# Kernel optimization log

Hardware: AMD Instinct MI355X
Metric: run time of the kernel (lower is better)

## Reference

```python
"""Hybrid bidirectional encoder trunk (2 layers) with parallel head groups.

Each layer: RMSNorm -> one combined input projection whose columns are split
between a multi-scale centred pooling mixer (4 channel groups, windows 2/4/8/16)
and a bidirectional order-2 Hyena long-convolution mixer -> concatenated
group outputs -> one output projection -> residual; then RMSNorm -> SwiGLU
FFN -> residual. 16 learned meta tokens are prepended before layer 1 and
dropped after the final RMSNorm.

Inputs:  x_prompt (BATCH, SEQ, D_MODEL), x_sample (DEC_BATCH, DEC_SEQ, D_MODEL),
         weights (leading DEPTH axis for per-layer arrays).
Outputs: (y_prompt (BATCH, SEQ, D_MODEL), y_sample (DEC_BATCH, DEC_SEQ, D_MODEL)).
"""
import math
import jax, jax.numpy as jnp
from jax import lax

D_MODEL = 2048
BATCH = 4
SEQ = 4096
DEPTH = 2
DEC_BATCH = 2
DEC_SEQ = 8192

N_META = 16
POOL_WIDTH = D_MODEL // 2
POOL_WINDOWS = (2, 4, 8, 16)
N_POOL_GROUPS = len(POOL_WINDOWS)
POOL_GROUP = POOL_WIDTH // N_POOL_GROUPS
HYENA_WIDTH = D_MODEL - POOL_WIDTH
HYENA_ORDER = 2
N_HYENA_PROJ = HYENA_ORDER + 1
SHORT_CONV = 3
FILTER_EMB = 33
FILTER_BANDS = (FILTER_EMB - 1) // 2
FILTER_WIDTH = 64
N_DIRS = 2
DECAY_TARGET = 1e-2
FAST_DECAY_PCT = 0.3
SLOW_DECAY_PCT = 1.5
IN_WIDTH = POOL_WIDTH + N_HYENA_PROJ * HYENA_WIDTH
FILTER_OUT = HYENA_ORDER * N_DIRS * HYENA_WIDTH
D_FF = -(-8 * D_MODEL // (3 * 256)) * 256
EPS = 1e-6


def rmsnorm(x, g):
    x32 = x.astype(jnp.float32)
    y = x32 * lax.rsqrt(jnp.mean(x32 * x32, axis=-1, keepdims=True) + EPS)
    return (y * g.astype(jnp.float32)).astype(x.dtype)


def pool_mixer(u, pool_w, pool_scale):
    B, L, C = u.shape
    u32 = u.astype(jnp.float32)
    cs = jnp.concatenate([jnp.zeros((B, 1, C), jnp.float32), jnp.cumsum(u32, axis=1)], axis=1)
    pos = jnp.arange(L)
    outs = []
    for g, w in enumerate(POOL_WINDOWS):
        lo = jnp.clip(pos - w // 2, 0, L)
        hi = jnp.clip(pos + w // 2, 0, L)
        csg = cs[..., g * POOL_GROUP:(g + 1) * POOL_GROUP]
        cnt = (hi - lo).astype(jnp.float32)[None, :, None]
        mean = (jnp.take(csg, hi, axis=1) - jnp.take(csg, lo, axis=1)) / cnt
        outs.append(mean - u32[..., g * POOL_GROUP:(g + 1) * POOL_GROUP])
    d = jnp.stack(outs, axis=2)
    y = jnp.einsum('blgc,gcd->blgd', d, pool_w.astype(jnp.float32)).reshape(B, L, C)
    return (y * pool_scale.astype(jnp.float32)).astype(u.dtype)


def short_conv(u, w, b):
    up = jnp.pad(u, ((0, 0), (1, 1), (0, 0)))
    return up[:, :-2] * w[0] + up[:, 1:-1] * w[1] + up[:, 2:] * w[2] + b


def hyena_filters(L, w1, b1, w2, b2, w3, b3, freq, w4):
    f32 = jnp.float32
    n = jnp.arange(L, dtype=f32)
    t = n / (L - 1)
    ang = (2.0 * math.pi / L) * n[:, None] * jnp.linspace(1e-4, FILTER_BANDS - 1, FILTER_BANDS, dtype=f32)[None, :]
    z = jnp.concatenate([t[:, None], jnp.cos(ang), -jnp.sin(ang)], axis=-1)
    fr = freq.astype(f32)
    h = jnp.sin(fr * (z @ w1.astype(f32) + b1.astype(f32)))
    h = jnp.sin(fr * (h @ w2.astype(f32) + b2.astype(f32)))
    h = jnp.sin(fr * (h @ w3.astype(f32) + b3.astype(f32)))
    k = (h @ w4.astype(f32)).reshape(L, HYENA_ORDER, N_DIRS, HYENA_WIDTH)
    deltas = jnp.linspace(math.log(DECAY_TARGET) / SLOW_DECAY_PCT,
                          math.log(DECAY_TARGET) / FAST_DECAY_PCT, HYENA_WIDTH, dtype=f32)
    decay = jnp.exp(-t[:, None] * jnp.abs(deltas)[None, :])
    return k * decay[:, None, None, :]


def long_conv(u, kf, kb, skip):
    B, L, C = u.shape
    u32 = u.astype(jnp.float32)
    kfull = jnp.concatenate([kf, jnp.zeros((1, C), jnp.float32), kb[:0:-1]], axis=0)
    U = jnp.fft.rfft(u32, n=2 * L, axis=1)
    K = jnp.fft.rfft(kfull, n=2 * L, axis=0)
    y = jnp.fft.irfft(U * K[None], n=2 * L, axis=1)[:, :L]
    return (y + u32 * skip.astype(jnp.float32)).astype(u.dtype)


def hyena_mixer(u, conv_w, conv_b, w1, b1, w2, b2, w3, b3, freq, w4, skip):
    L = u.shape[1]
    uc = short_conv(u, conv_w, conv_b)
    v, x1, x2 = jnp.split(uc, N_HYENA_PROJ, axis=-1)
    k = hyena_filters(L, w1, b1, w2, b2, w3, b3, freq, w4)
    z = x1 * long_conv(v, k[:, 0, 0], k[:, 0, 1], skip[0])
    return x2 * long_conv(z, k[:, 1, 0], k[:, 1, 1], skip[1])


def trunk(x, meta_tokens, norm1_g, in_proj, pool_w, pool_scale, hy_conv_w, hy_conv_b,
          flt_w1, flt_b1, flt_w2, flt_b2, flt_w3, flt_b3, flt_freq, flt_w4, hy_skip,
          out_proj, norm2_g, w_gate, w_up, w_down, final_g):
    B = x.shape[0]
    meta = jnp.broadcast_to(meta_tokens[None].astype(x.dtype), (B, N_META, D_MODEL))
    h = jnp.concatenate([meta, x], axis=1)
    for l in range(DEPTH):
        hn = rmsnorm(h, norm1_g[l])
        proj = hn @ in_proj[l]
        a = pool_mixer(proj[..., :POOL_WIDTH], pool_w[l], pool_scale[l])
        b = hyena_mixer(proj[..., POOL_WIDTH:], hy_conv_w[l], hy_conv_b[l],
                        flt_w1[l], flt_b1[l], flt_w2[l], flt_b2[l], flt_w3[l], flt_b3[l],
                        flt_freq[l], flt_w4[l], hy_skip[l])
        h = h + jnp.concatenate([a, b], axis=-1) @ out_proj[l]
        hn = rmsnorm(h, norm2_g[l])
        h = h + (jax.nn.silu(hn @ w_gate[l]) * (hn @ w_up[l])) @ w_down[l]
    return rmsnorm(h, final_g)[:, N_META:]


def setup_inputs(seed: int = 0) -> dict:
    key = jax.random.key(seed)
    ks = jax.random.split(key, 32)
    f32 = jnp.float32
    nrm = lambda k, shape, s: jax.random.normal(k, shape, f32) * s
    return {
        'x_prompt': nrm(ks[0], (BATCH, SEQ, D_MODEL), 1.0),
        'x_sample': nrm(ks[1], (DEC_BATCH, DEC_SEQ, D_MODEL), 1.0),
        'meta_tokens': nrm(ks[2], (N_META, D_MODEL), 1.0),
        'norm1_g': 1.0 + nrm(ks[3], (DEPTH, D_MODEL), 0.02),
        'in_proj': nrm(ks[4], (DEPTH, D_MODEL, IN_WIDTH), D_MODEL ** -0.5),
        'pool_w': nrm(ks[5], (DEPTH, N_POOL_GROUPS, POOL_GROUP, POOL_GROUP), POOL_GROUP ** -0.5),
        'pool_scale': 1.0 + nrm(ks[6], (DEPTH, POOL_WIDTH), 0.02),
        'hy_conv_w': nrm(ks[7], (DEPTH, SHORT_CONV, N_HYENA_PROJ * HYENA_WIDTH), SHORT_CONV ** -0.5),
        'hy_conv_b': nrm(ks[8], (DEPTH, N_HYENA_PROJ * HYENA_WIDTH), 0.02),
        'flt_w1': nrm(ks[9], (DEPTH, FILTER_EMB, FILTER_WIDTH), FILTER_EMB ** -0.5),
        'flt_b1': nrm(ks[10], (DEPTH, FILTER_WIDTH), 0.02),
        'flt_w2': nrm(ks[11], (DEPTH, FILTER_WIDTH, FILTER_WIDTH), FILTER_WIDTH ** -0.5),
        'flt_b2': nrm(ks[12], (DEPTH, FILTER_WIDTH), 0.02),
        'flt_w3': nrm(ks[13], (DEPTH, FILTER_WIDTH, FILTER_WIDTH), FILTER_WIDTH ** -0.5),
        'flt_b3': nrm(ks[14], (DEPTH, FILTER_WIDTH), 0.02),
        'flt_freq': 1.0 + nrm(ks[15], (DEPTH, FILTER_WIDTH), 0.02),
        'flt_w4': nrm(ks[16], (DEPTH, FILTER_WIDTH, FILTER_OUT), 0.05 * FILTER_WIDTH ** -0.5),
        'hy_skip': nrm(ks[17], (DEPTH, HYENA_ORDER, HYENA_WIDTH), 0.1),
        'out_proj': nrm(ks[18], (DEPTH, D_MODEL, D_MODEL), D_MODEL ** -0.5),
        'norm2_g': 1.0 + nrm(ks[19], (DEPTH, D_MODEL), 0.02),
        'w_gate': nrm(ks[20], (DEPTH, D_MODEL, D_FF), D_MODEL ** -0.5),
        'w_up': nrm(ks[21], (DEPTH, D_MODEL, D_FF), D_MODEL ** -0.5),
        'w_down': nrm(ks[22], (DEPTH, D_FF, D_MODEL), D_FF ** -0.5),
        'final_g': 1.0 + nrm(ks[23], (D_MODEL,), 0.02),
    }


def reference(x_prompt, x_sample, meta_tokens, norm1_g, in_proj, pool_w, pool_scale,
              hy_conv_w, hy_conv_b, flt_w1, flt_b1, flt_w2, flt_b2, flt_w3, flt_b3,
              flt_freq, flt_w4, hy_skip, out_proj, norm2_g, w_gate, w_up, w_down, final_g):
    y_prompt = trunk(x_prompt, meta_tokens, norm1_g, in_proj, pool_w, pool_scale, hy_conv_w, hy_conv_b,
                     flt_w1, flt_b1, flt_w2, flt_b2, flt_w3, flt_b3, flt_freq, flt_w4, hy_skip,
                     out_proj, norm2_g, w_gate, w_up, w_down, final_g)
    y_sample = trunk(x_sample, meta_tokens, norm1_g, in_proj, pool_w, pool_scale, hy_conv_w, hy_conv_b,
                     flt_w1, flt_b1, flt_w2, flt_b2, flt_w3, flt_b3, flt_freq, flt_w4, hy_skip,
                     out_proj, norm2_g, w_gate, w_up, w_down, final_g)
    return (y_prompt, y_sample)
```

## Files before the change

### kernel.hip

```cpp
#include <hip/hip_runtime.h>
#include <hip/hip_cooperative_groups.h>
#include <cstdio>
namespace cg = cooperative_groups;

#ifndef PHMASK
#define PHMASK 511
#endif
#ifndef SUB
#define SUB 7
#endif
#ifndef REPMASK
#define REPMASK 0
#endif
#ifndef HYREP
#define HYREP 1
#endif
#ifndef MEGA
#define MEGA 1
#endif

#define LAS __attribute__((address_space(3)))
typedef unsigned short bf16_t;
typedef short bf16x8 __attribute__((ext_vector_type(8)));
typedef float f32x4 __attribute__((ext_vector_type(4)));
typedef float f32x16 __attribute__((ext_vector_type(16)));
typedef unsigned u32x4 __attribute__((ext_vector_type(4)));
typedef unsigned u32x2 __attribute__((ext_vector_type(2)));

constexpr int DM = 2048, TREAL = 32768, TTOK = 32864, TP = 33024, DFF = 5632;
constexpr int NTHREADS = 512;
constexpr int LDS_BYTES = 147456;
constexpr float EPSN = 1e-6f;

constexpr size_t WS_TAIL = 0;
constexpr size_t WS_XA   = WS_TAIL + (size_t)256 * DM * 4;
constexpr size_t WS_WIN  = WS_XA + (size_t)TP * DM * 2;
constexpr size_t WS_WOUT = WS_WIN + (size_t)4096 * DM * 2;
constexpr size_t WS_WGU  = WS_WOUT + (size_t)DM * DM * 2;
constexpr size_t WS_WDN  = WS_WGU + (size_t)2 * DFF * DM * 2;
constexpr size_t WS_H3   = WS_WDN + (size_t)DM * DFF * 2;
constexpr size_t WS_W4T  = WS_H3 + (size_t)(8208 + 4112) * 64 * 4;
constexpr size_t WS_BIG  = WS_W4T + (size_t)4096 * 64 * 4;
constexpr size_t WS_P    = WS_BIG;
constexpr size_t WS_UT   = WS_P + (size_t)TP * 1024 * 2;
constexpr size_t WS_GFS  = WS_UT + (size_t)3072 * TP * 2;
constexpr size_t WS_GFP  = WS_GFS + (size_t)2048 * 16416 * 2;
constexpr size_t WS_HID  = WS_BIG;
constexpr size_t WS_BAR  = WS_BIG + (size_t)TP * DFF * 2;
constexpr size_t WS_END  = WS_BAR + 16384;
static_assert(WS_GFP + (size_t)2048 * 8224 * 2 <= WS_BAR, "big region");

struct Params {
    const float* in[24];
    float* out;
    unsigned char* ws;
};
typedef const __attribute__((address_space(4))) unsigned long long* kseg_t;
struct DP {
    kseg_t ks; int tid, bid, nb;
    __device__ __forceinline__ const float* in_(int k) const { return (const float*)ks[k]; }
    __device__ __forceinline__ float* out_() const { return (float*)ks[24]; }
    __device__ __forceinline__ unsigned char* ws_() const { return (unsigned char*)ks[25]; }
};

__device__ __forceinline__ unsigned cvt_pk_bf16(float lo, float hi) { unsigned r; asm volatile("v_cvt_pk_bf16_f32 %0, %1, %2" : "=v"(r) : "v"(lo), "v"(hi)); return r; }
__device__ __forceinline__ bf16_t f2bf(float f) { return (bf16_t)(cvt_pk_bf16(f, 0.f) & 0xffffu); }
__device__ __forceinline__ float bf2f(unsigned v) { return __uint_as_float(v << 16); }
__device__ __forceinline__ float bflo(unsigned w) { return __uint_as_float(w << 16); }
__device__ __forceinline__ float bfhi(unsigned w) { return __uint_as_float(w & 0xffff0000u); }
__device__ __forceinline__ float wave_sum(float v) {
#pragma unroll
    for (int o = 32; o >= 1; o >>= 1) v += __shfl_xor(v, o);
    return v;
}
__device__ __forceinline__ int seq_rbase(int sq) { return sq < 4 ? sq * 4096 : 16384 + (sq - 4) * 8192; }
__device__ __forceinline__ int seq_row(int sq, int p) { return p < 16 ? TREAL + 16 * sq + p : seq_rbase(sq) + p - 16; }

namespace pg8 {
constexpr int BM = 256, BK = 64, HALF = 128, HTB = HALF * BK * 2, STAGE_BYTES = 8 * HTB, NXCD = 8, WGM = 8;
__device__ __forceinline__ int lds_byte(int r, int c) { const int st = (r >> 4) * 2 + (c >> 5), rr = r & 15, cc = c & 31, ob = rr * 64 + cc * 2; return st * 1024 + (ob ^ (((ob >> 9) & 1) << 5)); }
__device__ __forceinline__ void stage_rc(int b, int& R, int& C) { const int st = b / 1024, sb = b % 1024, swz = sb ^ (((sb >> 9) & 1) << 5); R = (st >> 1) * 16 + swz / 64; C = (st & 1) * 32 + (swz % 64) / 2; }
__device__ __forceinline__ int perm32(int rho) { const int n = rho >> 4, i = rho & 15; return 8 * (i >> 2) + 4 * n + (i & 3); }

struct Unit { const char* a; const char* b; int pm, pn, prob; };
struct Prob { const bf16_t* A; const bf16_t* Bt; int nM, nN; };
struct Sched2 {
    const bf16_t* A0; const bf16_t* B0; const bf16_t* A1; const bf16_t* B1; int nM0, nN0, nM1, nN1, nwg0, nwg1; int K, ld, G, c;
    __device__ __forceinline__ void init(const Prob& p0, const Prob& p1, int K_, int G_, int c_) { A0 = p0.A; B0 = p0.Bt; A1 = p1.A; B1 = p1.Bt; nM0 = p0.nM; nN0 = p0.nN; nM1 = p1.nM; nN1 = p1.nN;
        nwg0 = nM0 * nN0; nwg1 = nM1 * nN1; K = K_; ld = K_; G = G_; c = c_; }
    __device__ __forceinline__ bool next(int i, Unit& u) const {
        long L = (long)i * G + c; int q = 0;
        if (L >= nwg0) { L -= nwg0; q = 1; if (L >= nwg1) return false; }
        const int nM = q ? nM1 : nM0, nN = q ? nN1 : nN0, nw = q ? nwg1 : nwg0;
        int wgid = (int)L; { const int qq = nw / NXCD, r = nw % NXCD, xcd = wgid % NXCD, off = wgid / NXCD; wgid = (xcd < r ? xcd * (qq + 1) : r * (qq + 1) + (xcd - r) * qq) + off; }
// ... 136 lines not shown
            const char* a3 = a2 + kstep; const char* b3 = b2 + kstep;
            PG8_LDB(B0, 0, 0); PG8_SCHED; PG8_LDA(At, 0, 0); PG8_STAGE(PG8_SA(1, 1), a1 + hstep, voffA);
            PG8_WAIT_L(8); PG8_BAR; PG8_WAIT_L(0); PG8_MMA(0, 0, At, B0); PG8_BAR; PG8_SCHED;
            PG8_LDB(B1, 0, 1); PG8_STAGE(PG8_SB(0, 0), b2, voffB);
            PG8_BAR; PG8_WAIT_L(0); PG8_MMA(0, 1, At, B1); PG8_BAR;
            PG8_LDA(At, 0, 1); PG8_STAGE(PG8_SA(0, 0), a2, voffA);
            PG8_BAR; PG8_WAIT_L(0); PG8_MMA(1, 0, At, B0); PG8_BAR; PG8_SCHED;
            PG8_STAGE(PG8_SB(0, 1), b2 + hstep, voffB);
            PG8_WAIT_V(6); PG8_BAR; PG8_MMA(1, 1, At, B1); PG8_BAR;
            PG8_LDB(B0, 1, 0); PG8_SCHED; PG8_LDA(At, 1, 0); PG8_STAGE(PG8_SA(0, 1), a2 + hstep, voffA);
            PG8_WAIT_L(8); PG8_BAR; PG8_WAIT_L(0); PG8_MMA(0, 0, At, B0); PG8_BAR; PG8_SCHED;
            PG8_LDB(B1, 1, 1); PG8_STAGE(PG8_SB(1, 0), b3, voffB);
            PG8_BAR; PG8_WAIT_L(0); PG8_MMA(0, 1, At, B1); PG8_BAR;
            PG8_LDA(At, 1, 1); PG8_STAGE(PG8_SA(1, 0), a3, voffA);
            PG8_BAR; PG8_WAIT_L(0); PG8_MMA(1, 0, At, B0); PG8_BAR; PG8_SCHED;
            PG8_STAGE(PG8_SB(1, 1), b3 + hstep, voffB);
            PG8_WAIT_V(6); PG8_BAR; PG8_MMA(1, 1, At, B1); PG8_BAR;
        }
        E(acc, cur, wr, wc, fr, fq);
        if (!has_next) break;
#pragma unroll
        for (int a = 0; a < 2; ++a)
#pragma unroll
            for (int b = 0; b < 2; ++b)
#pragma unroll
                for (int m = 0; m < 4; ++m)
#pragma unroll
                    for (int n = 0; n < 2; ++n) acc[a][b][m][n] = (f32x4){0.f, 0.f, 0.f, 0.f};
        cur = nxt; cA = nA; cB = nB; ++ui;
    }
    PG8_WAIT_V(0);
    if (wr == 0) PG8_BAR;
    PG8_BAR;
#undef PG8_SA
#undef PG8_SB
#undef PG8_STAGE
#undef PG8_LDA
#undef PG8_LDB
#undef PG8_MMA
#undef PG8_WAIT_V
#undef PG8_WAIT_L
#undef PG8_BAR
#undef PG8_SCHED
}
}

__device__ __forceinline__ void norm_rows(const DP& p, int mode, const float* gain) {
    const int lane = p.tid & 63, gw = p.bid * 8 + (p.tid >> 6), nw = p.nb * 8;
    float* tail = (float*)(p.ws_() + WS_TAIL); bf16_t* hn = (bf16_t*)(p.ws_() + WS_XA);
    const int nrows = (mode == 2) ? TREAL : TP;
    f32x4 g[8];
#pragma unroll
    for (int j = 0; j < 8; ++j) g[j] = *(const f32x4*)(gain + 4 * (lane + 64 * j));
    for (int r = gw; r < nrows; r += nw) {
        if (r >= TTOK) {
#pragma unroll
            for (int j = 0; j < 8; ++j) { *(u32x2*)(hn + (size_t)r * DM + 4 * (lane + 64 * j)) = (u32x2){0u, 0u};
                if (mode == 0) *(f32x4*)(tail + (size_t)(r - TREAL) * DM + 4 * (lane + 64 * j)) = (f32x4){0.f, 0.f, 0.f, 0.f}; }
            continue;
        }
        float* hrow = (r < TREAL) ? p.out_() + (size_t)r * DM : tail + (size_t)(r - TREAL) * DM;
        const float* src = hrow;
        if (mode == 0) src = (r < 16384) ? p.in_(0) + (size_t)r * DM : (r < TREAL) ? p.in_(1) + (size_t)(r - 16384) * DM : p.in_(2) + (size_t)((r - TREAL) & 15) * DM;
        f32x4 v[8]; float ss = 0.f;
#pragma unroll
        for (int j = 0; j < 8; ++j) { v[j] = *(const f32x4*)(src + 4 * (lane + 64 * j)); ss += v[j][0] * v[j][0] + v[j][1] * v[j][1] + v[j][2] * v[j][2] + v[j][3] * v[j][3]; }
        ss = wave_sum(ss);
        const float rstd = 1.0f / sqrtf(ss * (1.0f / DM) + EPSN);
#pragma unroll
        for (int j = 0; j < 8; ++j) {
            const f32x4 o = v[j] * rstd * g[j];
            if (mode == 0) *(f32x4*)(hrow + 4 * (lane + 64 * j)) = v[j];
            if (mode == 2) *(f32x4*)(hrow + 4 * (lane + 64 * j)) = o;
            else { u32x2 w; w.x = cvt_pk_bf16(o[0], o[1]); w.y = cvt_pk_bf16(o[2], o[3]); *(u32x2*)(hn + (size_t)r * DM + 4 * (lane + 64 * j)) = w; }
        }
    }
}

__device__ __forceinline__ void transpose_cvt(const DP& p, LAS unsigned char* lds, const float* src, int K, int N, bf16_t* dst, int ldd, int koff, int mode) {
    LAS float* tile = (LAS float*)lds;
    const int tid = p.tid, nkt = K / 64, nnt = N / 64, ntile = nkt * nnt;
    for (int t0 = p.bid * 4; t0 < ntile; t0 += p.nb * 4) {
        f32x4 v[4][2];
#pragma unroll
        for (int u = 0; u < 4; ++u) { const int t = (t0 + u < ntile) ? t0 + u : ntile - 1; const int k0 = (t / nnt) * 64, n0 = (t % nnt) * 64;
#pragma unroll
            for (int it = 0; it < 2; ++it) { const int e = tid + it * 512, kk = e >> 4, n4 = e & 15; v[u][it] = *(const f32x4*)(src + (size_t)(k0 + kk) * N + n0 + 4 * n4); } }
#pragma unroll
        for (int u = 0; u < 4; ++u)
#pragma unroll
            for (int it = 0; it < 2; ++it) { const int e = tid + it * 512, kk = e >> 4, n4 = e & 15; LAS float* tp = tile + u * 4160 + kk * 65 + 4 * n4;
                tp[0] = v[u][it][0]; tp[1] = v[u][it][1]; tp[2] = v[u][it][2]; tp[3] = v[u][it][3]; }
        __syncthreads();
#pragma unroll
        for (int u = 0; u < 4; ++u) if (t0 + u < ntile) { const int t = t0 + u, k0 = (t / nnt) * 64, n0 = (t % nnt) * 64;
            const int nn = tid >> 3, k8 = tid & 7; float f[8];
#pragma unroll
            for (int j = 0; j < 8; ++j) f[j] = tile[u * 4160 + (8 * k8 + j) * 65 + nn];
            const int n = n0 + nn; const int drow = (mode == 0) ? n : ((n >> 7) * 256 + (n & 127) + (mode == 2 ? 128 : 0));
            u32x4 w; w.x = cvt_pk_bf16(f[0], f[1]); w.y = cvt_pk_bf16(f[2], f[3]); w.z = cvt_pk_bf16(f[4], f[5]); w.w = cvt_pk_bf16(f[6], f[7]);
            *(u32x4*)(dst + (size_t)drow * ldd + koff + k0 + 8 * k8) = w; }
        __syncthreads();
    }
}
__device__ __forceinline__ void fold_pool(const DP& p, const float* pw, const float* sc, const float* wo, bf16_t* dst) {
    const int tid = p.tid;
    for (int it = p.bid; it < 512; it += p.nb) {
        const int g = it >> 7, c8 = (it >> 2) & 31, n = (it & 3) * 512 + tid;
        float acc[8];
#pragma unroll
        for (int e = 0; e < 8; ++e) acc[e] = 0.f;
        const float* pwr = pw + (size_t)(g * 256 + c8 * 8) * 256;
        for (int d = 0; d < 256; ++d) {
            const float wv = wo[(size_t)(g * 256 + d) * DM + n] * sc[g * 256 + d];
#pragma unroll
            for (int e = 0; e < 8; ++e) acc[e] += pwr[e * 256 + d] * wv;
        }
        u32x4 w; w.x = cvt_pk_bf16(acc[0], acc[1]); w.y = cvt_pk_bf16(acc[2], acc[3]); w.z = cvt_pk_bf16(acc[4], acc[5]); w.w = cvt_pk_bf16(acc[6], acc[7]);
        *(u32x4*)(dst + (size_t)n * DM + g * 256 + c8 * 8) = w;
    }
}
__device__ __forceinline__ void prep_weights(const DP& p, LAS unsigned char* lds, int l) {
    transpose_cvt(p, lds, p.in_(4) + (size_t)l * DM * 4096, DM, 4096, (bf16_t*)(p.ws_() + WS_WIN), DM, 0, 0);
    transpose_cvt(p, lds, p.in_(18) + (size_t)l * DM * DM + (size_t)1024 * DM, 1024, DM, (bf16_t*)(p.ws_() + WS_WOUT), DM, 1024, 0);
    transpose_cvt(p, lds, p.in_(20) + (size_t)l * DM * DFF, DM, DFF, (bf16_t*)(p.ws_() + WS_WGU), DM, 0, 1);
    transpose_cvt(p, lds, p.in_(21) + (size_t)l * DM * DFF, DM, DFF, (bf16_t*)(p.ws_() + WS_WGU), DM, 0, 2);
    transpose_cvt(p, lds, p.in_(22) + (size_t)l * DFF * DM, DFF, DM, (bf16_t*)(p.ws_() + WS_WDN), DFF, 0, 0);
    fold_pool(p, p.in_(5) + (size_t)l * 4 * 256 * 256, p.in_(6) + (size_t)l * 1024, p.in_(18) + (size_t)l * DM * DM, (bf16_t*)(p.ws_() + WS_WOUT));
    { const float* w4 = p.in_(16) + (size_t)l * 64 * 4096; float* w4t = (float*)(p.ws_() + WS_W4T);
      for (int i = p.bid * NTHREADS + p.tid; i < 4096 * 64; i += p.nb * NTHREADS) w4t[i] = w4[(size_t)(i & 63) * 4096 + (i >> 6)]; }
}

__device__ __forceinline__ void mlp_layer(LAS float* hl, int lane, int nin, const float* w, const float* b, const float* fr) {
    float acc[64];
#pragma unroll
    for (int j = 0; j < 64; ++j) acc[j] = b[j];
#pragma unroll 1
    for (int i = 0; i < nin; ++i) {
        const float hv = hl[i * 64 + lane];
#pragma unroll
        for (int j = 0; j < 64; ++j) acc[j] += hv * w[i * 64 + j];
    }
#pragma unroll
    for (int j = 0; j < 64; ++j) hl[j * 64 + lane] = __sinf(fr[j] * acc[j]);
}
__device__ __forceinline__ void filter_h3(const DP& p, LAS unsigned char* lds, int l) {
    const int lane = p.tid & 63, wv = __builtin_amdgcn_readfirstlane(p.tid >> 6), gw = __builtin_amdgcn_readfirstlane(p.bid * 8 + (p.tid >> 6)), nw = p.nb * 8;
    const float* w1 = p.in_(9) + (size_t)l * 33 * 64; const float* b1 = p.in_(10) + l * 64;
    const float* w2 = p.in_(11) + (size_t)l * 64 * 64; const float* b2 = p.in_(12) + l * 64;
    const float* w3 = p.in_(13) + (size_t)l * 64 * 64; const float* b3 = p.in_(14) + l * 64;
    const float* fr = p.in_(15) + l * 64;
    float* h3 = (float*)(p.ws_() + WS_H3);
    LAS float* hl = (LAS float*)lds + wv * 4096;
    for (int item = gw; item < 129 + 65; item += nw) {
        const int tr = item < 129 ? 1 : 0, tile = tr ? item : item - 129, L = tr ? 8208 : 4112;
        const int n = tile * 64 + lane; const bool valid = n < L;
        const float nf = (float)n, t = nf / (float)(L - 1);
        hl[lane] = t;
#pragma unroll
        for (int b = 0; b < 16; ++b) { const float band = 1e-4f + (float)b * ((15.0f - 1e-4f) / 15.0f);
            const float ang = (6.283185307179586f / (float)L) * nf * band; hl[(1 + b) * 64 + lane] = __cosf(ang); hl[(17 + b) * 64 + lane] = -__sinf(ang); }
        mlp_layer(hl, lane, 33, w1, b1, fr);
        mlp_layer(hl, lane, 64, w2, b2, fr);
        mlp_layer(hl, lane, 64, w3, b3, fr);
        if (valid) { float* o = h3 + (size_t)((tr ? 0 : 8208) + n) * 64;
#pragma unroll
            for (int j = 0; j < 16; ++j) *(f32x4*)(o + 4 * j) = (f32x4){hl[(4 * j) * 64 + lane], hl[(4 * j + 1) * 64 + lane], hl[(4 * j + 2) * 64 + lane], hl[(4 * j + 3) * 64 + lane]}; }
    }
}
__device__ __forceinline__ bf16x8 cvt8(const f32x4 a, const f32x4 b) { u32x4 o; o.x = cvt_pk_bf16(a[0], a[1]); o.y = cvt_pk_bf16(a[2], a[3]); o.z = cvt_pk_bf16(b[0], b[1]); o.w = cvt_pk_bf16(b[2], b[3]); return __builtin_bit_cast(bf16x8, o); }
__device__ __forceinline__ void filter_gen(const DP& p, LAS unsigned char* lds, int l) {
    const int skipb = (p.nb == 256) ? 16 : 0;
    if (p.bid < skipb) return;
    const int lane = p.tid & 63, wv = __builtin_amdgcn_readfirstlane(p.tid >> 6), gw = __builtin_amdgcn_readfirstlane((p.bid - skipb) * 8 + (p.tid >> 6)), nw = (p.nb - skipb) * 8;
    const float* w4t = (const float*)(p.ws_() + WS_W4T); const float* h3 = (const float*)(p.ws_() + WS_H3);
    const float* skip = p.in_(17) + (size_t)l * 2 * 1024;
    LAS bf16_t* S = (LAS bf16_t*)(lds + wv * 8448);
    const int col = lane & 31, hh = lane >> 5;
    constexpr int NS = 2 * 65 * 8, NPI = 2 * 33 * 8;
    for (int item = gw; item < NS + NPI; item += nw) {
        const int tr = item < NS ? 1 : 0, it2 = tr ? item : item - NS;
        const int L = tr ? 8208 : 4112, GL = 2 * L;
        const int part = it2 & 7, bd = it2 >> 3, dir = bd & 1, b = bd >> 1, o = part >> 2, ct0 = (part & 3) * 8;
        const int nbase = 128 * b + dir;
        const float invL1 = 1.0f / (float)(L - 1);
        bf16x8 A[4][4];
#pragma unroll
        for (int r = 0; r < 4; ++r) {
            int n = nbase + 32 * r + col; n = n < L ? n : L - 1;
            const float* hr = h3 + (size_t)((tr ? 0 : 8208) + n) * 64 + 8 * hh;
#pragma unroll
            for (int s4 = 0; s4 < 4; ++s4) A[r][s4] = cvt8(*(const f32x4*)(hr + 16 * s4), *(const f32x4*)(hr + 16 * s4 + 4));
        }
        bf16_t* gbase = (bf16_t*)(p.ws_() + (tr ? WS_GFS : WS_GFP)) + (size_t)o * 1024 * GL;
        const int ebase = dir ? L + 128 * b : L - 128 * b - 128;
#pragma unroll 1
        for (int ct = 0; ct < 8; ++ct) {
            const int c = (ct0 + ct) * 32 + col;
            const float* wr = w4t + (size_t)(o * 2048 + dir * 1024 + c) * 64 + 8 * hh;
            bf16x8 Bf[4];
#pragma unroll
            for (int s4 = 0; s4 < 4; ++s4) Bf[s4] = cvt8(*(const f32x4*)(wr + 16 * s4), *(const f32x4*)(wr + 16 * s4 + 4));
            const float d0 = -3.0701134573253946f, d1 = -15.350567286626973f;
            const float kc = -fabsf(d0 + (float)c * ((d1 - d0) / 1023.0f)) * 1.4426950408889634f;
            const float sk = skip[o * 1024 + c];
#pragma unroll
            for (int r = 0; r < 4; ++r) {
                f32x16 acc;
#pragma unroll
                for (int i = 0; i < 16; ++i) acc[i] = 0.f;
#pragma unroll
                for (int s4 = 0; s4 < 4; ++s4) acc = __builtin_amdgcn_mfma_f32_32x32x16_bf16(A[r][s4], Bf[s4], acc, 0, 0, 0);
#pragma unroll
                for (int q = 0; q < 4; ++q) {
                    const int nl0 = 32 * r + 8 * q + 4 * hh;
                    float v[4];
#pragma unroll
                    for (int e = 0; e < 4; ++e) { const int n = nbase + nl0 + e; const float t = (float)n * invL1;
                        v[e] = acc[4 * q + e] * __builtin_amdgcn_exp2f(t * kc); }
                    if (r == 0 && q == 0) v[0] += (nbase + nl0 == 0 && dir == 0) ? sk : 0.f;
                    u32x2 w;
                    if (dir) { w.x = cvt_pk_bf16(v[0], v[1]); w.y = cvt_pk_bf16(v[2], v[3]); *(LAS u32x2*)(S + col * 132 + nl0) = w; }
                    else     { w.x = cvt_pk_bf16(v[3], v[2]); w.y = cvt_pk_bf16(v[1], v[0]); *(LAS u32x2*)(S + col * 132 + 124 - nl0) = w; }
                }
            }
#pragma unroll
            for (int u = 0; u < 8; ++u) {
                const int id = u * 64 + lane, colr = id >> 4, k = id & 15;
                const u32x2 lo = *(const LAS u32x2*)(S + colr * 132 + 8 * k), hi = *(const LAS u32x2*)(S + colr * 132 + 8 * k + 4);
                const int e0 = ebase + 8 * k;
                if ((unsigned)e0 <= (unsigned)(GL - 8)) *(u32x4*)(gbase + (size_t)((ct0 + ct) * 32 + colr) * GL + e0) = (u32x4){lo.x, lo.y, hi.x, hi.y};
            }
        }
    }
}

__device__ __forceinline__ void pool_acc(float (&s)[8], const u32x4 v, float sg) {
    s[0] += sg * bflo(v.x); s[1] += sg * bfhi(v.x); s[2] += sg * bflo(v.y); s[3] += sg * bfhi(v.y); s[4] += sg * bflo(v.z); s[5] += sg * bfhi(v.z); s[6] += sg * bflo(v.w); s[7] += sg * bfhi(v.w);
}
__device__ __forceinline__ void pool_window(const DP& p) {
    const bf16_t* P = (const bf16_t*)(p.ws_() + WS_P); bf16_t* mix = (bf16_t*)(p.ws_() + WS_XA);
    const int total = (4 * 257 + 2 * 513) * 128;
    for (int idx = p.bid * NTHREADS + p.tid; idx < total; idx += p.nb * NTHREADS) {
        const int run = idx >> 7, c8 = idx & 127;
        int sq, r, L;
        if (run < 4 * 257) { sq = run / 257; r = run - sq * 257; L = 4112; } else { const int r2 = run - 4 * 257; sq = 4 + r2 / 513; r = r2 - (sq - 4) * 513; L = 8208; }
        const int hw = 1 << (c8 >> 5), p0 = 16 * r;
        const bf16_t* Pc = P + 8 * c8;
        float s[8];
#pragma unroll
        for (int e = 0; e < 8; ++e) s[e] = 0.f;
        { const int lo = p0 - hw < 0 ? 0 : p0 - hw, hi = p0 + hw > L ? L : p0 + hw;
          for (int q = lo; q < hi; ++q) pool_acc(s, *(const u32x4*)(Pc + (size_t)seq_row(sq, q) * 1024), 1.0f); }
#pragma unroll 4
        for (int i = 0; i < 16; ++i) {
            const int pp = p0 + i;
            const int lo = pp - hw < 0 ? 0 : pp - hw, hi = pp + hw > L ? L : pp + hw;
            const float inv = 1.0f / (float)(hi - lo);
            const int row = seq_row(sq, pp);
            const u32x4 v = *(const u32x4*)(Pc + (size_t)row * 1024);
            u32x4 w;
            w.x = cvt_pk_bf16(s[0] * inv - bflo(v.x), s[1] * inv - bfhi(v.x)); w.y = cvt_pk_bf16(s[2] * inv - bflo(v.y), s[3] * inv - bfhi(v.y));
            w.z = cvt_pk_bf16(s[4] * inv - bflo(v.z), s[5] * inv - bfhi(v.z)); w.w = cvt_pk_bf16(s[6] * inv - bflo(v.w), s[7] * inv - bfhi(v.w));
            *(u32x4*)(mix + (size_t)row * DM + 8 * c8) = w;
            if (pp + hw < L) pool_acc(s, *(const u32x4*)(Pc + (size_t)seq_row(sq, pp + hw) * 1024), 1.0f);
            if (pp - hw >= 0) pool_acc(s, *(const u32x4*)(Pc + (size_t)seq_row(sq, pp - hw) * 1024), -1.0f);
        }
    }
}

constexpr int HYH_U = 0, HYH_FB = 35840, HYH_ZB = HYH_FB + 33280, HYH_RED = HYH_ZB + 512, HYH_SIZE = HYH_RED + 1024;
static_assert(2 * HYH_SIZE <= LDS_BYTES, "hyena LDS");
constexpr int FPAD = 176;
template <int TR> struct HG;
template <> struct HG<1> { static constexpr int L = 8208, B = 2, NSB = 16, BSE = 8720, NIN = 513, SQ0 = 4; };
template <> struct HG<0> { static constexpr int L = 4112, B = 4, NSB = 8,  BSE = 4416, NIN = 257, SQ0 = 0; };
__device__ __forceinline__ int uphys(int q) { return q + 8 * (q >> 7); }

struct ARaw { u32x2 w01, w23, w45; };
__device__ __forceinline__ ARaw hy_raw_a(const LAS unsigned char* p8) { ARaw r; r.w01 = *(const LAS u32x2*)p8; r.w23 = *(const LAS u32x2*)(p8 + 8); r.w45 = *(const LAS u32x2*)(p8 + 16); return r; }
__device__ __forceinline__ bf16x8 hy_fin_a(const ARaw& r, bool dsel, unsigned bsh) {
    const unsigned s0 = dsel ? r.w01.y : r.w01.x, s1 = dsel ? r.w23.x : r.w01.y, s2 = dsel ? r.w23.y : r.w23.x, s3 = dsel ? r.w45.x : r.w23.y, s4 = dsel ? r.w45.y : r.w45.x;
    u32x4 o; o.x = __builtin_amdgcn_alignbit(s1, s0, bsh); o.y = __builtin_amdgcn_alignbit(s2, s1, bsh); o.z = __builtin_amdgcn_alignbit(s3, s2, bsh); o.w = __builtin_amdgcn_alignbit(s4, s3, bsh);
    return __builtin_bit_cast(bf16x8, o);
}
template <int TR>
__device__ __forceinline__ void hy_conv(LAS unsigned char* hl, int wq, int lane, f32x16 (&acc)[4]) {
    typedef HG<TR> G;
    const LAS unsigned char* Ub = hl + HYH_U; const LAS unsigned char* FBb = hl + HYH_FB;
    asm volatile("" : "+v"(lane));
    const int n = lane & 31, h = lane >> 5;
    const int sbi = n % G::NSB, beta = n / G::NSB, sb0 = wq * G::NSB;
    const int abase = FPAD + (G::L - 1) - n + 8 * h;
    const int ab2 = 2 * abase, ab8 = ab2 & ~7; const bool dsel = (ab2 & 4) != 0; const unsigned bsh = (ab2 & 2) ? 16u : 0u;
    constexpr int KS = (G::L - 16) / 16 + 8 * (G::NSB - 1) + 1, NIT = (KS + 1) / 2, NOUT = (NIT + 3) / 4;
    const int dlo = 128 * sb0 - (G::L - 16);
    constexpr int MMAX = (G::L - 16) / 128;
#pragma unroll
    for (int r = 0; r < 4; ++r)
#pragma unroll
        for (int i = 0; i < 16; ++i) acc[r][i] = 0.f;
    bf16x8 qe[4], qo[4];
#pragma unroll
    for (int r = 0; r < 4; ++r) { qe[r] = hy_fin_a(hy_raw_a(FBb + (ab8 - 2 * (dlo + 32 * r))), dsel, bsh); qo[r] = hy_fin_a(hy_raw_a(FBb + (ab8 - 2 * (dlo + 16 + 32 * r))), dsel, bsh); }
    const int ub2 = 2 * (beta * G::BSE + 8 * h);
    int M = sbi + MMAX;
    const LAS unsigned char* zb = hl + HYH_ZB + 256;
#define HY_PB(MM, first) ({ const bool v_ = (first) ? ((unsigned)(MM) <= (unsigned)MMAX) : ((unsigned)((MM) - 1) < (unsigned)MMAX); v_ ? (Ub + ub2 + 272 * (MM)) : zb; })
    const LAS unsigned char* pb0 = HY_PB(M, true); const LAS unsigned char* pb1 = HY_PB(M, false);
    bf16x8 be = *(const LAS bf16x8*)pb0, bo = *(const LAS bf16x8*)(pb1 - 2 * (16 + 8));
    unsigned pa = (unsigned)(size_t)(FBb + (ab8 - 2 * (dlo + 128))) - 320u;
#define HY_DSR64(dst, addr, off)  asm volatile("ds_read_b64 %0, %1 offset:%2"  : "=v"(dst) : "v"(addr), "n"(off))
#define HY_DSR128(dst, addr, off) asm volatile("ds_read_b128 %0, %1 offset:%2" : "=v"(dst) : "v"(addr), "n"(off))
#pragma unroll 1
    for (int I = 0; I < NOUT; ++I) {
        const LAS unsigned char* pn0 = HY_PB(M - 1, true); const LAS unsigned char* pn1 = HY_PB(M - 1, false);
        const unsigned b1a = (unsigned)(size_t)pb1 - 256u, n0a = (unsigned)(size_t)pn0, n1a = (unsigned)(size_t)pn1 - 256u;
#pragma unroll
        for (int j = 0; j < 4; ++j) {
            ARaw ra, rb; bf16x8 nbe, nbo;
// ... 201 lines not shown
    for (;;) {
        sum = 0u; cnt = 0u; mine = 0u;
#pragma unroll
        for (unsigned j = 0; j < 16; ++j) { const unsigned c = xb_ld(&bar[XB_XCNT(j)]); sum += c; cnt += (c > 0u) ? 1u : 0u; mine = (j == x) ? c : mine; }
        if (sum == G) break;
        __builtin_amdgcn_s_sleep(1);
        if ((++sp & 255u) == 0u) { if (xb_ld(&bar[XB_TMO])) break; if (sp > XB_SPIN_CAP) { atomicAdd(&bar[XB_TMO], 1u); break; } }
    }
    nloc = mine > 0u ? mine : 1u; nx = cnt > 0u ? cnt : 1u;
}
__device__ __forceinline__ void xcd_barrier(unsigned* bar, unsigned x, volatile LAS unsigned* st, unsigned G, int tid) {
    asm volatile("s_waitcnt vmcnt(0)" ::: "memory");
    __syncthreads();
    if (tid == 0) {
        __builtin_amdgcn_s_waitcnt(0);
        unsigned nloc = st[0], nx = st[1];
        if (nloc == 0u) { xcd_barrier_complete(bar, x, G, nloc, nx); st[0] = nloc; st[1] = nx; }
        const unsigned old = xb_add(&bar[XB_XSUB(x)], 1u);
        const unsigned gen = old / nloc;
        if (old + 1u == (gen + 1u) * nloc) {
            __builtin_amdgcn_fence(__ATOMIC_RELEASE, "agent");
            asm volatile("s_waitcnt vmcnt(0)" ::: "memory");
            const unsigned og = xb_add(&bar[XB_TOP], 1u);
            const unsigned tg = og / nx;
            if (og + 1u == (tg + 1u) * nx) xb_add(&bar[XB_TOPGEN], 1u);
            else XB_SPIN(xb_ld(&bar[XB_TOPGEN]) == tg, bar);
            __builtin_amdgcn_fence(__ATOMIC_ACQUIRE, "agent");
            xb_add(&bar[XB_XGEN(x)], 1u);
            asm volatile("s_waitcnt vmcnt(0)" ::: "memory");
        } else {
            XB_SPIN(xb_ld(&bar[XB_XGEN(x)]) == gen, bar);
            __builtin_amdgcn_fence(__ATOMIC_ACQUIRE, "agent");
            asm volatile("s_waitcnt vmcnt(0)" ::: "memory");
        }
    }
    __syncthreads();
}

constexpr int NPHASES = 17;
__device__ __forceinline__ void run_phase(const DP& p, LAS unsigned char* lds, int ph) {
    const int l = (ph == 0) ? 0 : (ph - 1) / 8, jj = (ph - 1) % 8, k = (ph == 0) ? 0 : (jj < 2 ? jj + 1 : (jj == 2 ? 8 : jj));
    const int G = p.nb, cbx = p.bid;
    bf16_t* XA = (bf16_t*)(p.ws_() + WS_XA);
    switch (k) {
#if (PHMASK >> 0) & 1
    case 0: {
#if SUB & 1
        norm_rows(p, 0, p.in_(3));
#endif
#if SUB & 2
        prep_weights(p, lds, 0);
#endif
#if SUB & 4
        __syncthreads(); filter_h3(p, lds, 0);
#endif
    } break;
#endif
#if (PHMASK >> 1) & 1
    case 1: {
        pg8::Prob p0{XA, (const bf16_t*)(p.ws_() + WS_WIN), TP / 256, 4};
        pg8::Prob p1{(const bf16_t*)(p.ws_() + WS_WIN) + (size_t)1024 * DM, XA, 12, TP / 256};
        pg8::Sched2 S; S.init(p0, p1, DM, G, cbx);
        pg8::EpiStore E{{(bf16_t*)(p.ws_() + WS_P), (bf16_t*)(p.ws_() + WS_UT)}, {1024, TP}};
#ifndef NOG1
        pg8::gemm_phase<pg8::EpiStore, pg8::Sched2>(p, lds, S, E);
#endif
#ifndef NOFG
        { DP p2 = p; asm volatile("" : "+v"(p2.tid));
          __syncthreads(); filter_gen(p2, lds, l); }
#endif
    } break;
#endif
#if (PHMASK >> 2) & 1
    case 2: {
#ifndef NOHY
        hyena_phase(p, lds, l);
#endif
#ifndef NOPOOL
        pool_window(p);
#endif
    } break;
#endif
#if (PHMASK >> 8) & 1
    case 8: hyena_transpose(p, lds); break;
#endif
#if (PHMASK >> 3) & 1
    case 3: {
        pg8::Prob p0{XA, (const bf16_t*)(p.ws_() + WS_WOUT), TREAL / 256, DM / 256};
        pg8::Prob p1{XA, XA, 0, 0};
        pg8::Sched2 S; S.init(p0, p1, DM, G, cbx);
        pg8::EpiResid E{p.out_(), (float*)(p.ws_() + WS_TAIL)};
        pg8::gemm_phase<pg8::EpiResid, pg8::Sched2>(p, lds, S, E);
        if (l == 0) {
            pg8::SchedSplit S2{XA, (const bf16_t*)(p.ws_() + WS_WOUT), DM / 256, 8, 256, DM, G, cbx};
            pg8::EpiResidAtomic E2{(float*)(p.ws_() + WS_TAIL)};
            DP p2 = p; asm volatile("" : "+v"(p2.tid));
            pg8::gemm_phase<pg8::EpiResidAtomic, pg8::SchedSplit>(p2, lds, S2, E2);
        }
    } break;
#endif
#if (PHMASK >> 4) & 1
    case 4: norm_rows(p, 1, p.in_(19) + (size_t)l * DM); break;
#endif
#if (PHMASK >> 5) & 1
    case 5: {
        pg8::Prob p0{XA, (const bf16_t*)(p.ws_() + WS_WGU), l == 0 ? TP / 256 : TREAL / 256, 2 * DFF / 256};
        pg8::Prob p1{XA, XA, 0, 0};
        pg8::Sched2 S; S.init(p0, p1, DM, G, cbx);
        pg8::EpiSwiGLU E{(bf16_t*)(p.ws_() + WS_HID)};
        pg8::gemm_phase<pg8::EpiSwiGLU, pg8::Sched2>(p, lds, S, E);
    } break;
#endif
#if (PHMASK >> 6) & 1
    case 6: {
        pg8::Prob p0{(const bf16_t*)(p.ws_() + WS_HID), (const bf16_t*)(p.ws_() + WS_WDN), TREAL / 256, DM / 256};
        pg8::Prob p1{XA, XA, 0, 0};
        pg8::Sched2 S; S.init(p0, p1, DFF, G, cbx);
        pg8::EpiResid E{p.out_(), (float*)(p.ws_() + WS_TAIL)};
        pg8::gemm_phase<pg8::EpiResid, pg8::Sched2>(p, lds, S, E);
        if (l == 0) {
            pg8::SchedSplit S2{(const bf16_t*)(p.ws_() + WS_HID), (const bf16_t*)(p.ws_() + WS_WDN), DM / 256, 11, 512, DFF, G, cbx};
            pg8::EpiResidAtomic E2{(float*)(p.ws_() + WS_TAIL)};
            DP p2 = p; asm volatile("" : "+v"(p2.tid));
            pg8::gemm_phase<pg8::EpiResidAtomic, pg8::SchedSplit>(p2, lds, S2, E2);
        }
    } break;
#endif
#if (PHMASK >> 7) & 1
    case 7: {
        if (l == 0) { norm_rows(p, 1, p.in_(3) + DM); prep_weights(p, lds, 1); __syncthreads(); filter_h3(p, lds, 1); }
        else norm_rows(p, 2, p.in_(23));
    } break;
#endif
    }
}

__global__ void __launch_bounds__(NTHREADS, 2) mega_fwd(Params pk, int ph_lo, int ph_hi) {
    DP p;
    extern __shared__ __attribute__((aligned(16))) unsigned char lds_raw[];
    LAS unsigned char* lds = (LAS unsigned char*)lds_raw;
    cg::grid_group grid = cg::this_grid();
    volatile LAS unsigned* xst = (volatile LAS unsigned*)(lds + (LDS_BYTES - 16));
    if (threadIdx.x == 0) { xst[0] = 0u; xst[1] = 0u; }
    __syncthreads();
    unsigned* xbar = (unsigned*)(pk.ws + WS_BAR);
    const unsigned xcc = xb_xcc_id();
    if (threadIdx.x == 0) (void)xb_add(&xbar[XB_XCNT(xcc)], 1u);
    const int wave_s = __builtin_amdgcn_readfirstlane(threadIdx.x >> 6);
    for (int ph = ph_lo; ph < ph_hi; ++ph) {
        { kseg_t ks = (kseg_t)__builtin_amdgcn_kernarg_segment_ptr(); unsigned z0 = 0u; asm volatile("" : "+s"(z0));
          int t = wave_s * 64 + (int)__builtin_amdgcn_mbcnt_hi(~0u, __builtin_amdgcn_mbcnt_lo(~0u, z0)), b = blockIdx.x, n = gridDim.x;
          asm volatile("" : "+s"(ks), "+v"(t), "+s"(b), "+s"(n));
          p.ks = ks; p.tid = t; p.bid = b; p.nb = n; }
        run_phase(p, lds, ph);
#if REPMASK
        { const int j2 = (ph - 1) % 8, kk = (ph == 0) ? 0 : (j2 < 2 ? j2 + 1 : (j2 == 2 ? 8 : j2));
          if (((REPMASK >> kk) & 1) && ph != 16) { grid.sync(); run_phase(p, lds, ph); } }
#endif
        if (ph + 1 < ph_hi) {
            if (ph == ph_lo) grid.sync();
            else xcd_barrier(xbar, xcc, xst, gridDim.x, p.tid);
        }
    }
}

extern "C" void kernel_launch(void* const* d_in, const int* in_sizes, int n_in, void* d_out, int out_size, void* d_ws, size_t ws_size, hipStream_t stream) {
    static int grid = 0;
    if (grid == 0) {
        if (n_in != 24 || ws_size < WS_END) { fprintf(stderr, "kernel_launch: need 24 inputs and %zu bytes of workspace (got %d, %zu)\n", (size_t)WS_END, n_in, ws_size); grid = -1; return; }
        int dev = 0, cus = 0, per_cu = 0;
        hipGetDevice(&dev);
        hipDeviceGetAttribute(&cus, hipDeviceAttributeMultiprocessorCount, dev);
        if (hipFuncSetAttribute((const void*)mega_fwd, hipFuncAttributeMaxDynamicSharedMemorySize, LDS_BYTES) != hipSuccess) { fprintf(stderr, "hipFuncSetAttribute failed\n"); grid = -1; return; }
        hipOccupancyMaxActiveBlocksPerMultiprocessor(&per_cu, (const void*)mega_fwd, NTHREADS, LDS_BYTES);
        if (per_cu < 1) per_cu = 1;
        (void)hipGetLastError();
        grid = cus;
    }
    if (grid < 0) return;
    Params p{};
    for (int i = 0; i < 24; ++i) p.in[i] = (const float*)d_in[i];
    p.out = (float*)d_out; p.ws = (unsigned char*)d_ws;
#if MEGA
// ... 10 lines not shown
```

Before: 9.014 ms.

## Prefetch norm rows, tile pooling through LDS, and hoist layer-1 filter MLP

```diff
diff --git a/kernel.hip b/kernel.hip
--- a/kernel.hip
+++ b/kernel.hip
@@ -39,7 +39,7 @@
 constexpr size_t WS_WGU  = WS_WOUT + (size_t)DM * DM * 2;
 constexpr size_t WS_WDN  = WS_WGU + (size_t)2 * DFF * DM * 2;
 constexpr size_t WS_H3   = WS_WDN + (size_t)DM * DFF * 2;
-constexpr size_t WS_W4T  = WS_H3 + (size_t)(8208 + 4112) * 64 * 4;
+constexpr size_t WS_W4T  = WS_H3 + (size_t)2 * (8208 + 4112) * 64 * 4;
 constexpr size_t WS_BIG  = WS_W4T + (size_t)4096 * 64 * 4;
 constexpr size_t WS_P    = WS_BIG;
 constexpr size_t WS_UT   = WS_P + (size_t)TP * 1024 * 2;
@@ -282,29 +282,40 @@
     f32x4 g[8];
 #pragma unroll
     for (int j = 0; j < 8; ++j) g[j] = *(const f32x4*)(gain + 4 * (lane + 64 * j));
+#define NR_SRC(rr) ((mode == 0) ? (((rr) < 16384) ? p.in_(0) + (size_t)(rr) * DM : ((rr) < TREAL) ? p.in_(1) + (size_t)((rr) - 16384) * DM : p.in_(2) + (size_t)(((rr) - TREAL) & 15) * DM) \
+                                : (((rr) < TREAL) ? p.out_() + (size_t)(rr) * DM : tail + (size_t)((rr) - TREAL) * DM))
+    f32x4 v[8], vn[8];
+    if (gw < nrows && gw < TTOK) { const float* src = NR_SRC(gw);
+#pragma unroll
+        for (int j = 0; j < 8; ++j) v[j] = *(const f32x4*)(src + 4 * (lane + 64 * j)); }
     for (int r = gw; r < nrows; r += nw) {
+        const int rn = r + nw;
+        if (rn < nrows && rn < TTOK) { const float* srcn = NR_SRC(rn);
+#pragma unroll
+            for (int j = 0; j < 8; ++j) vn[j] = *(const f32x4*)(srcn + 4 * (lane + 64 * j)); }
         if (r >= TTOK) {
 #pragma unroll
             for (int j = 0; j < 8; ++j) { *(u32x2*)(hn + (size_t)r * DM + 4 * (lane + 64 * j)) = (u32x2){0u, 0u};
                 if (mode == 0) *(f32x4*)(tail + (size_t)(r - TREAL) * DM + 4 * (lane + 64 * j)) = (f32x4){0.f, 0.f, 0.f, 0.f}; }
-            continue;
-        }
-        float* hrow = (r < TREAL) ? p.out_() + (size_t)r * DM : tail + (size_t)(r - TREAL) * DM;
-        const float* src = hrow;
-        if (mode == 0) src = (r < 16384) ? p.in_(0) + (size_t)r * DM : (r < TREAL) ? p.in_(1) + (size_t)(r - 16384) * DM : p.in_(2) + (size_t)((r - TREAL) & 15) * DM;
-        f32x4 v[8]; float ss = 0.f;
-#pragma unroll
-        for (int j = 0; j < 8; ++j) { v[j] = *(const f32x4*)(src + 4 * (lane + 64 * j)); ss += v[j][0] * v[j][0] + v[j][1] * v[j][1] + v[j][2] * v[j][2] + v[j][3] * v[j][3]; }
-        ss = wave_sum(ss);
-        const float rstd = 1.0f / sqrtf(ss * (1.0f / DM) + EPSN);
-#pragma unroll
-        for (int j = 0; j < 8; ++j) {
-            const f32x4 o = v[j] * rstd * g[j];
-            if (mode == 0) *(f32x4*)(hrow + 4 * (lane + 64 * j)) = v[j];
-            if (mode == 2) *(f32x4*)(hrow + 4 * (lane + 64 * j)) = o;
-            else { u32x2 w; w.x = cvt_pk_bf16(o[0], o[1]); w.y = cvt_pk_bf16(o[2], o[3]); *(u32x2*)(hn + (size_t)r * DM + 4 * (lane + 64 * j)) = w; }
-        }
-    }
+        } else {
+            float* hrow = (r < TREAL) ? p.out_() + (size_t)r * DM : tail + (size_t)(r - TREAL) * DM;
+            float ss = 0.f;
+#pragma unroll
+            for (int j = 0; j < 8; ++j) ss += v[j][0] * v[j][0] + v[j][1] * v[j][1] + v[j][2] * v[j][2] + v[j][3] * v[j][3];
+            ss = wave_sum(ss);
+            const float rstd = 1.0f / sqrtf(ss * (1.0f / DM) + EPSN);
+#pragma unroll
+            for (int j = 0; j < 8; ++j) {
+                const f32x4 o = v[j] * rstd * g[j];
+                if (mode == 0) *(f32x4*)(hrow + 4 * (lane + 64 * j)) = v[j];
+                if (mode == 2) *(f32x4*)(hrow + 4 * (lane + 64 * j)) = o;
+                else { u32x2 w; w.x = cvt_pk_bf16(o[0], o[1]); w.y = cvt_pk_bf16(o[2], o[3]); *(u32x2*)(hn + (size_t)r * DM + 4 * (lane + 64 * j)) = w; }
+            }
+        }
+#pragma unroll
+        for (int j = 0; j < 8; ++j) v[j] = vn[j];
+    }
+#undef NR_SRC
 }
 
 __device__ __forceinline__ void transpose_cvt(const DP& p, LAS unsigned char* lds, const float* src, int K, int N, bf16_t* dst, int ldd, int koff, int mode) {
@@ -380,9 +391,10 @@
     const float* w2 = p.in_(11) + (size_t)l * 64 * 64; const float* b2 = p.in_(12) + l * 64;
     const float* w3 = p.in_(13) + (size_t)l * 64 * 64; const float* b3 = p.in_(14) + l * 64;
     const float* fr = p.in_(15) + l * 64;
-    float* h3 = (float*)(p.ws_() + WS_H3);
+    float* h3 = (float*)(p.ws_() + WS_H3) + (size_t)l * (8208 + 4112) * 64;
     LAS float* hl = (LAS float*)lds + wv * 4096;
-    for (int item = gw; item < 129 + 65; item += nw) {
+    int item0 = gw - l * (nw / 2); if (item0 < 0) item0 += nw;
+    for (int item = item0; item < 129 + 65; item += nw) {
         const int tr = item < 129 ? 1 : 0, tile = tr ? item : item - 129, L = tr ? 8208 : 4112;
         const int n = tile * 64 + lane; const bool valid = n < L;
         const float nf = (float)n, t = nf / (float)(L - 1);
@@ -403,7 +415,7 @@
     const int skipb = (p.nb == 256) ? 16 : 0;
     if (p.bid < skipb) return;
     const int lane = p.tid & 63, wv = __builtin_amdgcn_readfirstlane(p.tid >> 6), gw = __builtin_amdgcn_readfirstlane((p.bid - skipb) * 8 + (p.tid >> 6)), nw = (p.nb - skipb) * 8;
-    const float* w4t = (const float*)(p.ws_() + WS_W4T); const float* h3 = (const float*)(p.ws_() + WS_H3);
+    const float* w4t = (const float*)(p.ws_() + WS_W4T); const float* h3 = (const float*)(p.ws_() + WS_H3) + (size_t)l * (8208 + 4112) * 64;
     const float* skip = p.in_(17) + (size_t)l * 2 * 1024;
     LAS bf16_t* S = (LAS bf16_t*)(lds + wv * 8448);
     const int col = lane & 31, hh = lane >> 5;
@@ -468,34 +480,45 @@
 __device__ __forceinline__ void pool_acc(float (&s)[8], const u32x4 v, float sg) {
     s[0] += sg * bflo(v.x); s[1] += sg * bfhi(v.x); s[2] += sg * bflo(v.y); s[3] += sg * bfhi(v.y); s[4] += sg * bflo(v.z); s[5] += sg * bfhi(v.z); s[6] += sg * bflo(v.w); s[7] += sg * bfhi(v.w);
 }
-__device__ __forceinline__ void pool_window(const DP& p) {
+__device__ __forceinline__ void pool_window(const DP& p, LAS unsigned char* lds) {
     const bf16_t* P = (const bf16_t*)(p.ws_() + WS_P); bf16_t* mix = (bf16_t*)(p.ws_() + WS_XA);
-    const int total = (4 * 257 + 2 * 513) * 128;
-    for (int idx = p.bid * NTHREADS + p.tid; idx < total; idx += p.nb * NTHREADS) {
-        const int run = idx >> 7, c8 = idx & 127;
+    LAS bf16_t* T = (LAS bf16_t*)lds;
+    const int tid = p.tid;
+    const int nitem = (4 * 65 + 2 * 129) * 4;
+    for (int item = p.bid; item < nitem; item += p.nb) {
+        const int g = item & 3, ch = item >> 2;
         int sq, r, L;
-        if (run < 4 * 257) { sq = run / 257; r = run - sq * 257; L = 4112; } else { const int r2 = run - 4 * 257; sq = 4 + r2 / 513; r = r2 - (sq - 4) * 513; L = 8208; }
-        const int hw = 1 << (c8 >> 5), p0 = 16 * r;
-        const bf16_t* Pc = P + 8 * c8;
-        float s[8];
-#pragma unroll
-        for (int e = 0; e < 8; ++e) s[e] = 0.f;
-        { const int lo = p0 - hw < 0 ? 0 : p0 - hw, hi = p0 + hw > L ? L : p0 + hw;
-          for (int q = lo; q < hi; ++q) pool_acc(s, *(const u32x4*)(Pc + (size_t)seq_row(sq, q) * 1024), 1.0f); }
-#pragma unroll 4
-        for (int i = 0; i < 16; ++i) {
-            const int pp = p0 + i;
-            const int lo = pp - hw < 0 ? 0 : pp - hw, hi = pp + hw > L ? L : pp + hw;
-            const float inv = 1.0f / (float)(hi - lo);
-            const int row = seq_row(sq, pp);
-            const u32x4 v = *(const u32x4*)(Pc + (size_t)row * 1024);
-            u32x4 w;
-            w.x = cvt_pk_bf16(s[0] * inv - bflo(v.x), s[1] * inv - bfhi(v.x)); w.y = cvt_pk_bf16(s[2] * inv - bflo(v.y), s[3] * inv - bfhi(v.y));
-            w.z = cvt_pk_bf16(s[4] * inv - bflo(v.z), s[5] * inv - bfhi(v.z)); w.w = cvt_pk_bf16(s[6] * inv - bflo(v.w), s[7] * inv - bfhi(v.w));
-            *(u32x4*)(mix + (size_t)row * DM + 8 * c8) = w;
-            if (pp + hw < L) pool_acc(s, *(const u32x4*)(Pc + (size_t)seq_row(sq, pp + hw) * 1024), 1.0f);
-            if (pp - hw >= 0) pool_acc(s, *(const u32x4*)(Pc + (size_t)seq_row(sq, pp - hw) * 1024), -1.0f);
-        }
+        if (ch < 4 * 65) { sq = ch / 65; r = ch - sq * 65; L = 4112; } else { const int c2 = ch - 4 * 65; sq = 4 + c2 / 129; r = c2 - (sq - 4) * 129; L = 8208; }
+        const int hw = 1 << g, p0 = 64 * r, nrow = 64 + 2 * hw;
+        for (int idx = tid; idx < nrow * 32; idx += NTHREADS) {
+            const int j = idx >> 5, c8 = idx & 31, q = p0 - hw + j;
+            u32x4 v = (u32x4){0u, 0u, 0u, 0u};
+            if (q >= 0 && q < L) v = *(const u32x4*)(P + (size_t)seq_row(sq, q) * 1024 + g * 256 + 8 * c8);
+            *(LAS u32x4*)(T + j * 264 + 8 * c8) = v;
+        }
+        __syncthreads();
+        {
+            const int c8 = tid & 31, run = tid >> 5, pb = p0 + 4 * run;
+            if (pb < L) {
+                float s[8];
+#pragma unroll
+                for (int e = 0; e < 8; ++e) s[e] = 0.f;
+                for (int t = 0; t < 2 * hw; ++t) pool_acc(s, *(const LAS u32x4*)(T + (4 * run + t) * 264 + 8 * c8), 1.0f);
+#pragma unroll
+                for (int i = 0; i < 4; ++i) {
+                    const int pp = pb + i;
+                    const int lo = pp - hw < 0 ? 0 : pp - hw, hi = pp + hw > L ? L : pp + hw;
+                    const float inv = 1.0f / (float)(hi - lo);
+                    const u32x4 v = *(const LAS u32x4*)(T + (4 * run + i + hw) * 264 + 8 * c8);
+                    u32x4 w;
+                    w.x = cvt_pk_bf16(s[0] * inv - bflo(v.x), s[1] * inv - bfhi(v.x)); w.y = cvt_pk_bf16(s[2] * inv - bflo(v.y), s[3] * inv - bfhi(v.y));
+                    w.z = cvt_pk_bf16(s[4] * inv - bflo(v.z), s[5] * inv - bfhi(v.z)); w.w = cvt_pk_bf16(s[6] * inv - bflo(v.w), s[7] * inv - bfhi(v.w));
+                    if (pp < L) *(u32x4*)(mix + (size_t)seq_row(sq, pp) * DM + g * 256 + 8 * c8) = w;
+                    if (i < 3) { pool_acc(s, *(const LAS u32x4*)(T + (4 * run + i + 2 * hw) * 264 + 8 * c8), 1.0f); pool_acc(s, *(const LAS u32x4*)(T + (4 * run + i) * 264 + 8 * c8), -1.0f); }
+                }
+            }
+        }
+        __syncthreads();
     }
 }
 
@@ -803,7 +826,7 @@
         prep_weights(p, lds, 0);
 #endif
 #if SUB & 4
-        __syncthreads(); filter_h3(p, lds, 0);
+        __syncthreads(); filter_h3(p, lds, 0); filter_h3(p, lds, 1);
 #endif
     } break;
 #endif
@@ -828,7 +851,7 @@
         hyena_phase(p, lds, l);
 #endif
 #ifndef NOPOOL
-        pool_window(p);
+        __syncthreads(); pool_window(p, lds);
 #endif
     } break;
 #endif
@@ -879,7 +902,7 @@
 #endif
 #if (PHMASK >> 7) & 1
     case 7: {
-        if (l == 0) { norm_rows(p, 1, p.in_(3) + DM); prep_weights(p, lds, 1); __syncthreads(); filter_h3(p, lds, 1); }
+        if (l == 0) { norm_rows(p, 1, p.in_(3) + DM); prep_weights(p, lds, 1); }
         else norm_rows(p, 2, p.in_(23));
     } break;
 #endif
```

After: 8.871 ms. About the same (-1.6%).
